# Kernel tuning notes

Measured on AMD Instinct MI355X. Metric: run time of the kernel, lower is better.

Reference implementation:

```python
"""Hybrid bidirectional encoder trunk (4 layers) applied to two request groups with shared weights.

Inputs:
  x_prompt (BATCH, SEQ, D_MODEL), x_sample (DEC_BATCH, DEC_SEQ, D_MODEL), plus learned parameters
  (per-layer parameters are stacked along a leading DEPTH axis).
Outputs:
  (y_prompt (BATCH, SEQ, D_MODEL), y_sample (DEC_BATCH, DEC_SEQ, D_MODEL)).

Per layer (pre-RMSNorm, plain residual adds):
  h = h + 1/2 * SwiGLU_1(norm(h))
  u = norm(h); p = u @ w_in   (one combined projection -> q | k | v | conv B | conv C | conv x | gate_attn | gate_conv)
  a = GQA(q, k, v) with per-head RMS-normed q/k and 2-D axial rotary, bidirectional, 128-query blocks -> @ w_o_attn
  c = (B * dwconv3(C * x_conv)) @ w_o_conv
  h = h + (sigmoid(gate_attn) * a + sigmoid(gate_conv) * c) @ w_merge
  h = h + 1/2 * SwiGLU_2(norm(h))
16 learned meta tokens are prepended before layer 1 and dropped after the final RMSNorm.
"""
import jax, jax.numpy as jnp
from jax import lax
import numpy as np

D_MODEL = 1024
BATCH = 4
SEQ = 4096
DEPTH = 4
DEC_BATCH = 16
DEC_SEQ = 2048

N_META = 16
GRID_W = 64
HEAD_DIM = 64
N_Q_HEADS = 16
N_KV_HEADS = 4
Q_PER_KV = N_Q_HEADS // N_KV_HEADS
ATTN_WIDTH = N_Q_HEADS * HEAD_DIM
KV_WIDTH = N_KV_HEADS * HEAD_DIM
CONV_WIDTH = D_MODEL
CONV_K = 3
D_FF = 2816
Q_BLOCK = 128
ROPE_BASE = 10000.0
NORM_EPS = 1e-6
ROPE_HALF = HEAD_DIM // 2
IN_WIDTH = ATTN_WIDTH + 2 * KV_WIDTH + 3 * CONV_WIDTH + 2 * D_MODEL


def rmsnorm(x, g):
    xf = x.astype(jnp.float32)
    y = xf * lax.rsqrt(jnp.mean(xf * xf, axis=-1, keepdims=True) + NORM_EPS)
    return (y * g.astype(jnp.float32)).astype(x.dtype)


def swiglu(x, w_gate, w_up, w_down):
    return (jax.nn.silu(x @ w_gate) * (x @ w_up)) @ w_down


def axial_angles(n_tok):
    """Rotary cos/sin for meta tokens + grid tokens. Returns 4 arrays of shape (N_META + n_tok, ROPE_HALF // 2)."""
    rows = n_tok // GRID_W
    row = jnp.repeat(jnp.arange(rows, dtype=jnp.float32), GRID_W)
    col = jnp.tile(jnp.arange(GRID_W, dtype=jnp.float32), rows)
    meta_row = jnp.full((N_META,), -1.0, dtype=jnp.float32)
    meta_col = jnp.arange(N_META, dtype=jnp.float32)
    row = jnp.concatenate([meta_row, row])
    col = jnp.concatenate([meta_col, col])
    inv_freq = ROPE_BASE ** (-jnp.arange(0, ROPE_HALF, 2, dtype=jnp.float32) / ROPE_HALF)
    ang_r = row[:, None] * inv_freq[None, :]
    ang_c = col[:, None] * inv_freq[None, :]
    return jnp.cos(ang_r), jnp.sin(ang_r), jnp.cos(ang_c), jnp.sin(ang_c)


def rope_rotate(x, cos, sin):
    x1, x2 = jnp.split(x, 2, axis=-1)
    c = cos[None, :, None, :]
    s = sin[None, :, None, :]
    return jnp.concatenate([x1 * c - x2 * s, x2 * c + x1 * s], axis=-1)


def axial_rope(x, angles):
    cos_r, sin_r, cos_c, sin_c = angles
    xf = x.astype(jnp.float32)
    out = jnp.concatenate([rope_rotate(xf[..., :ROPE_HALF], cos_r, sin_r),
                           rope_rotate(xf[..., ROPE_HALF:], cos_c, sin_c)], axis=-1)
    return out.astype(x.dtype)


def blocked_gqa(q, k, v):
    """q: (B, L, Hkv, G, hd) pre-scaled; k, v: (B, L, Hkv, hd). Bidirectional over all L keys.
    Meta-token queries form their own leading block; the real tokens are swept in Q_BLOCK-query blocks."""
    b, l = q.shape[0], q.shape[1]

    def attend(qb):
        s = jnp.einsum('bqkgd,bskd->bkgqs', qb, k).astype(jnp.float32)
        p = jax.nn.softmax(s, axis=-1).astype(v.dtype)
        return jnp.einsum('bkgqs,bskd->bqkgd', p, v)

    meta_out = attend(q[:, :N_META])
    real = q[:, N_META:]
    n_blk = real.shape[1] // Q_BLOCK
    blocks = real.reshape(b, n_blk, Q_BLOCK, N_KV_HEADS, Q_PER_KV, HEAD_DIM).transpose(1, 0, 2, 3, 4, 5)
    out = lax.map(attend, blocks)
    out = out.transpose(1, 0, 2, 3, 4, 5).reshape(b, n_blk * Q_BLOCK, N_KV_HEADS, Q_PER_KV, HEAD_DIM)
    return jnp.concatenate([meta_out, out], axis=1).reshape(b, l, ATTN_WIDTH)


def centred_dwconv(x, w, bias):
    xp = jnp.pad(x, ((0, 0), (1, 1), (0, 0)))
    return w[0] * xp[:, :-2] + w[1] * xp[:, 1:-1] + w[2] * xp[:, 2:] + bias


def token_mixer(u, angles, w_in, conv_w, conv_b, q_norm, k_norm, w_o_attn, w_o_conv, w_merge):
    b, l, _ = u.shape
    p = u @ w_in
    splits = np.cumsum([ATTN_WIDTH, KV_WIDTH, KV_WIDTH, CONV_WIDTH, CONV_WIDTH, CONV_WIDTH, D_MODEL])
    q, k, v, cb, cc, cx, g_attn, g_conv = jnp.split(p, splits, axis=-1)
    q = q.reshape(b, l, N_Q_HEADS, HEAD_DIM)
    k = k.reshape(b, l, N_KV_HEADS, HEAD_DIM)
    v = v.reshape(b, l, N_KV_HEADS, HEAD_DIM)
    q = axial_rope(rmsnorm(q, q_norm), angles) * (HEAD_DIM ** -0.5)
    k = axial_rope(rmsnorm(k, k_norm), angles)
    q = q.reshape(b, l, N_KV_HEADS, Q_PER_KV, HEAD_DIM)
    a = blocked_gqa(q, k, v) @ w_o_attn
    c = (cb * centred_dwconv(cc * cx, conv_w, conv_b)) @ w_o_conv
    merged = jax.nn.sigmoid(g_attn) * a + jax.nn.sigmoid(g_conv) * c
    return merged @ w_merge


def trunk(x, meta_tokens, ffn1_norm, ffn1_w_gate, ffn1_w_up, ffn1_w_down, mix_norm, w_in, conv_w,
          conv_b, q_norm, k_norm, w_o_attn, w_o_conv, w_merge, ffn2_norm, ffn2_w_gate, ffn2_w_up,
          ffn2_w_down, final_norm):
    b, n_tok, _ = x.shape
    meta = jnp.broadcast_to(meta_tokens.astype(x.dtype)[None], (b, N_META, D_MODEL))
    h = jnp.concatenate([meta, x], axis=1)
    angles = axial_angles(n_tok)
    for i in range(DEPTH):
        h = h + 0.5 * swiglu(rmsnorm(h, ffn1_norm[i]), ffn1_w_gate[i], ffn1_w_up[i], ffn1_w_down[i])
        h = h + token_mixer(rmsnorm(h, mix_norm[i]), angles, w_in[i], conv_w[i], conv_b[i], q_norm[i],
                            k_norm[i], w_o_attn[i], w_o_conv[i], w_merge[i])
        h = h + 0.5 * swiglu(rmsnorm(h, ffn2_norm[i]), ffn2_w_gate[i], ffn2_w_up[i], ffn2_w_down[i])
    h = rmsnorm(h, final_norm)
    return h[:, N_META:]


def setup_inputs(seed: int = 0) -> dict:
    key = jax.random.key(seed)
    ks = jax.random.split(key, 24)

    def nrm(k, shape, scale):
        return jax.random.normal(k, shape, dtype=jnp.float32) * scale

    def gain(k, shape):
        return 1.0 + nrm(k, shape, 0.01)

    return {
        "x_prompt": nrm(ks[0], (BATCH, SEQ, D_MODEL), 1.0),
        "x_sample": nrm(ks[1], (DEC_BATCH, DEC_SEQ, D_MODEL), 1.0),
        "meta_tokens": nrm(ks[2], (N_META, D_MODEL), 1.0),
        "ffn1_norm": gain(ks[3], (DEPTH, D_MODEL)),
        "ffn1_w_gate": nrm(ks[4], (DEPTH, D_MODEL, D_FF), D_MODEL ** -0.5),
        "ffn1_w_up": nrm(ks[5], (DEPTH, D_MODEL, D_FF), D_MODEL ** -0.5),
        "ffn1_w_down": nrm(ks[6], (DEPTH, D_FF, D_MODEL), D_FF ** -0.5),
        "mix_norm": gain(ks[7], (DEPTH, D_MODEL)),
        "w_in": nrm(ks[8], (DEPTH, D_MODEL, IN_WIDTH), D_MODEL ** -0.5),
        "conv_w": nrm(ks[9], (DEPTH, CONV_K, CONV_WIDTH), CONV_K ** -0.5),
        "conv_b": nrm(ks[10], (DEPTH, CONV_WIDTH), 0.01),
        "q_norm": gain(ks[11], (DEPTH, HEAD_DIM)),
        "k_norm": gain(ks[12], (DEPTH, HEAD_DIM)),
        "w_o_attn": nrm(ks[13], (DEPTH, ATTN_WIDTH, D_MODEL), ATTN_WIDTH ** -0.5),
        "w_o_conv": nrm(ks[14], (DEPTH, CONV_WIDTH, D_MODEL), CONV_WIDTH ** -0.5),
        "w_merge": nrm(ks[15], (DEPTH, D_MODEL, D_MODEL), D_MODEL ** -0.5),
        "ffn2_norm": gain(ks[16], (DEPTH, D_MODEL)),
        "ffn2_w_gate": nrm(ks[17], (DEPTH, D_MODEL, D_FF), D_MODEL ** -0.5),
        "ffn2_w_up": nrm(ks[18], (DEPTH, D_MODEL, D_FF), D_MODEL ** -0.5),
        "ffn2_w_down": nrm(ks[19], (DEPTH, D_FF, D_MODEL), D_FF ** -0.5),
        "final_norm": gain(ks[20], (D_MODEL,)),
    }


def reference(x_prompt, x_sample, meta_tokens, ffn1_norm, ffn1_w_gate, ffn1_w_up, ffn1_w_down, mix_norm,
              w_in, conv_w, conv_b, q_norm, k_norm, w_o_attn, w_o_conv, w_merge, ffn2_norm, ffn2_w_gate,
              ffn2_w_up, ffn2_w_down, final_norm):
    y_prompt = trunk(x_prompt, meta_tokens, ffn1_norm, ffn1_w_gate, ffn1_w_up, ffn1_w_down, mix_norm, w_in,
                     conv_w, conv_b, q_norm, k_norm, w_o_attn, w_o_conv, w_merge, ffn2_norm, ffn2_w_gate,
                     ffn2_w_up, ffn2_w_down, final_norm)
    y_sample = trunk(x_sample, meta_tokens, ffn1_norm, ffn1_w_gate, ffn1_w_up, ffn1_w_down, mix_norm, w_in,
                     conv_w, conv_b, q_norm, k_norm, w_o_attn, w_o_conv, w_merge, ffn2_norm, ffn2_w_gate,
                     ffn2_w_up, ffn2_w_down, final_norm)
    return (y_prompt, y_sample)
```

## Files before the change

kernel.hip:

```cpp
#include <hip/hip_runtime.h>
#include <hip/hip_cooperative_groups.h>
#include <hip/hip_bf16.h>
#include <cstdio>
#include <cstdint>
#include <cmath>
namespace cg = cooperative_groups;
namespace pg8 {
#define PG8_LAS __attribute__((address_space(3)))
typedef unsigned short bf16_t;
typedef short bf16x8 __attribute__((ext_vector_type(8)));
typedef float f32x4 __attribute__((ext_vector_type(4)));
typedef unsigned u32x4 __attribute__((ext_vector_type(4)));
constexpr int BM = 256, BK = 64, HALF = 128, HTB = HALF * BK * 2  , STAGE_BYTES = 8 * HTB, NXCD = 8, WGM = 8;

__host__ __device__ __forceinline__ int lds_byte(int r, int c) { const int st = (r >> 4) * 2 + (c >> 5), rr = r & 15, cc = c & 31, ob = rr * 64 + cc * 2; return st * 1024 + (ob ^ (((ob >> 9) & 1) << 5)); }
__host__ __device__ __forceinline__ void stage_rc(int b, int& R, int& C) { const int st = b / 1024, sb = b % 1024, swz = sb ^ (((sb >> 9) & 1) << 5); R = (st >> 1) * 16 + swz / 64; C = (st & 1) * 32 + (swz % 64) / 2; }
__host__ __device__ __forceinline__ int perm32(int rho) { const int n = rho >> 4, i = rho & 15; return 8 * (i >> 2) + 4 * n + (i & 3); }

struct Unit { int pm, pn, sub; };
struct Gemm { const bf16_t* A; const bf16_t* Bt; int M, N, K; };

struct StaticOrder {
    int nM, nN, nwg, G, c;
    __host__ __device__ void init(int M, int N, int G_, int c_) { nM = M / BM; nN = N / BM; nwg = nM * nN; G = G_; c = c_; }
// ... 284 lines not shown
    SBAR(); \
    GAPB(o[0]=__builtin_amdgcn_mfma_f32_32x32x16_bf16(PAF(0),VFR(0),o[0],0,0,0), C0,0); \
    GAPB(o[1]=__builtin_amdgcn_mfma_f32_32x32x16_bf16(PAF(0),VFR(4),o[1],0,0,0), C0,4); \
    KRD(GL,0); GAPB(o[0]=__builtin_amdgcn_mfma_f32_32x32x16_bf16(PAF(1),VFR(1),o[0],0,0,0), C0,8); \
    KRD(GL,1); GAPB(o[1]=__builtin_amdgcn_mfma_f32_32x32x16_bf16(PAF(1),VFR(5),o[1],0,0,0), C0,12); \
    KRD(GL,2); GAPB(o[0]=__builtin_amdgcn_mfma_f32_32x32x16_bf16(PAF(2),VFR(2),o[0],0,0,0), C1,0); \
    KRD(GL,3); GAPB(o[1]=__builtin_amdgcn_mfma_f32_32x32x16_bf16(PAF(2),VFR(6),o[1],0,0,0), C1,4); \
    GAPB(o[0]=__builtin_amdgcn_mfma_f32_32x32x16_bf16(PAF(3),VFR(3),o[0],0,0,0), C1,8); \
    GAPB(o[1]=__builtin_amdgcn_mfma_f32_32x32x16_bf16(PAF(3),VFR(7),o[1],0,0,0), C1,12); \
    }while(0)
  int t=1;
  #undef CMASK
  #define CMASK(P0,P1,t) do{}while(0)
  for(;t+5<NT;t+=2){
    STEP(pB0,pB1,pA0,pA1,t,true,true,true);     WAIT_BAR(2); RESC(); ROT();
    STEP(pA0,pA1,pB0,pB1,t+1,true,true,true);   WAIT_BAR(2); RESC(); ROT();
  }
  #undef CMASK
  #define CMASK(P0,P1,t) do{ if((t)>=NT-2)kmask(P0,P1,L-64*(t),hi);}while(0)
  #define ENDW(tt) do{ if((tt)+3<NT){WAIT_BAR(2);} else if((tt)+2<NT){WAIT_BAR(1);} else {WAIT_BAR(0);} }while(0)
  for(;t+1<NT;t+=2){
    STEP(pB0,pB1,pA0,pA1,t,(t+3<NT),(t+1<NT),(t+1<NT));       ENDW(t);   RESC(); ROT();
    STEP(pA0,pA1,pB0,pB1,t+1,(t+4<NT),(t+2<NT),(t+2<NT));     ENDW(t+1); RESC(); ROT();
  }
  STEP(pB0,pB1,pA0,pA1,NT-1,false,false,false); RESC();
  { float sacc=pB0[0]+pB0[1]; _Pragma("unroll") for(int r=2;r<16;++r)sacc+=pB0[r]; _Pragma("unroll") for(int r=0;r<16;++r)sacc+=pB1[r]; l_reg+=sacc;
    pw0=(u32x4){PKW(pB0,0),PKW(pB0,2),PKW(pB0,4),PKW(pB0,6)};pw1=(u32x4){PKW(pB0,8),PKW(pB0,10),PKW(pB0,12),PKW(pB0,14)};pw2=(u32x4){PKW(pB1,0),PKW(pB1,2),PKW(pB1,4),PKW(pB1,6)};pw3=(u32x4){PKW(pB1,8),PKW(pB1,10),PKW(pB1,12),PKW(pB1,14)};
    SBAR(); pv(o,vb0+sl_cur,PAF(0),PAF(1),PAF(2),PAF(3)); }
  #undef PKW
  #undef PAF
  #undef VFR
  #undef PIN
  #undef MX3
  #undef GAPA
  #undef GAPB
  #undef EX
  #undef VRD
  #undef KRD
  #undef STEP
  #undef ENDW
  {auto rr=__builtin_amdgcn_permlane32_swap(__float_as_uint(l_reg),__float_as_uint(l_reg),false,false);l_reg=__uint_as_float(rr[0])+__uint_as_float(rr[1]);}
  if(hi==0)wsf[32+r32]=l_reg;asm volatile("s_waitcnt lgkmcnt(0)":::"memory");
  float rli[16];
  #pragma unroll
  for(int r=0;r<16;++r)rli[r]=__builtin_amdgcn_rcpf(wsf[32+crow(r,hi)]);
  bf16*Ow=O+(rowbase+q0+rh*QBLK)*QP+(4*kvh+qh)*D;
  { bf16*stg=(bf16*)(shm+LDS_OST)+wid*2048;
    #pragma unroll
    for(int r=0;r<16;++r){const int orow=crow(r,hi);
      #pragma unroll
      for(int d0=0;d0<2;++d0)stg[orow*64+d0*32+r32]=__float2bfloat16(o[d0][r]*rli[r]);}
    asm volatile("s_waitcnt lgkmcnt(0)":::"memory");
    #pragma unroll
    for(int i=0;i<4;++i){const int row=i*8+(lane>>3),ch=lane&7; const u32x4 v=*(const u32x4*)(stg+row*64+ch*8); if(q0+rh*QBLK+row<L)ATTN_STORE16(Ow+(long)row*QP+ch*8,v);} }
  asm volatile("s_waitcnt lgkmcnt(0)\n\ts_barrier":::"memory");
  #undef DMA_K
  #undef DMA_V
  #undef CMASK
  #undef START
  #undef RESC
  #undef ROT
}
constexpr int ATTN_LDS_BYTES=LDS_BYTES;
#undef SBAR
#undef WAIT_BAR
}
constexpr int DM = 1024, FF = 2816, NLAYER = 4;
constexpr int LP = 4112, LS = 2064, NSEQ_P = 4, NSEQ_S = 16, ROWS_P = NSEQ_P * LP  , T_ROWS = ROWS_P + NSEQ_S * LS  ;
constexpr int TPAD = 49664, NMT = TPAD / 256;
constexpr int NWIN = 4608;
constexpr float NORM_EPS = 1e-6f;
constexpr float QSCALE = 0.125f * 1.4426950408889634f;
constexpr int ATT_UNITS_P = NSEQ_P * 4 * 65, ATT_UNITS_S = NSEQ_S * 4 * 33, ATT_UNITS = ATT_UNITS_P + ATT_UNITS_S;

constexpr size_t MiB = 1u << 20;
constexpr int CW_BAR = 4096;
constexpr size_t WS_CTL = 0;
constexpr size_t WS_ROPE = MiB / 4;
constexpr size_t WS_HMETA = 3 * MiB / 2;
constexpr size_t WS_SSQ = 3 * MiB;
constexpr size_t WS_W = 8 * MiB;
constexpr size_t W_GU1 = 0, W_D1 = W_GU1 + (size_t)5632 * 1024 * 2, W_IN = W_D1 + (size_t)1024 * 2816 * 2, W_GC = W_IN + (size_t)NWIN * 1024 * 2, W_OC = W_GC + 2 * MiB,
                 W_GA = W_OC + 2 * MiB, W_OA = W_GA + 2 * MiB, W_M = W_OA + 2 * MiB, W_GU2 = W_M + 2 * MiB, W_D2 = W_GU2 + (size_t)5632 * 1024 * 2, W_END = W_D2 + (size_t)1024 * 2816 * 2;
constexpr size_t WS_HB = 64 * MiB;
constexpr size_t ROWB = (size_t)TPAD * 1024 * 2;
constexpr size_t WS_BIG = WS_HB + 98 * MiB;
constexpr size_t WS_Q = WS_BIG, WS_K = WS_Q + ROWB, WS_V = WS_K + ROWB / 4, WS_CB = WS_V + ROWB / 4, WS_Z = WS_CB + ROWB, WS_END = WS_Z + ROWB;
constexpr size_t WS_HID = WS_BIG;
constexpr size_t WS_SCR = WS_K;
static_assert((CW_BAR + 3456) * 4 <= (int)WS_ROPE && WS_ROPE + (size_t)LP * 64 * 4 <= WS_HMETA && WS_HMETA + (size_t)20 * 16 * 1024 * 4 <= WS_SSQ && WS_SSQ + (size_t)TPAD * 16 * 4 <= WS_W, "d_ws map (small regions)");
static_assert(W_END <= 56 * MiB && ROWB <= 98 * MiB && (size_t)TPAD * FF * 2 <= WS_END - WS_BIG && 256 * 131072 <= ROWB / 2, "d_ws map");

constexpr int RING_BYTES = 131072, MISC_OFF = RING_BYTES + 320, PTAB_OFF = RING_BYTES + 1024, LDS_BYTES = 147456;
constexpr int NWAVES = 8;

#define GAS __attribute__((address_space(1)))
#define LAS __attribute__((address_space(3)))
typedef unsigned short bf16;
typedef unsigned v4u __attribute__((ext_vector_type(4)));
typedef float f32x4 __attribute__((ext_vector_type(4)));
__device__ __forceinline__ unsigned f2bf(float f) { unsigned u = __builtin_bit_cast(unsigned, f); return (u + 0x7fffu + ((u >> 16) & 1u)) >> 16; }
__device__ __forceinline__ unsigned pk2(float lo, float hi) { return pg8::cvt_pk_bf16(lo, hi); }
__device__ __forceinline__ float bflo(unsigned u) { return __builtin_bit_cast(float, u << 16); }
__device__ __forceinline__ float bfhi(unsigned u) { return __builtin_bit_cast(float, u & 0xffff0000u); }
__device__ __forceinline__ float wave_sum(float v) {
#pragma unroll
    for (int o = 1; o < 64; o <<= 1) v += __shfl_xor(v, o);
    return v;
}
__device__ __forceinline__ void rowinfo(int r, int& pos, int& L) {
    if (r < ROWS_P) { L = LP; pos = r % LP; } else if (r < T_ROWS) { L = LS; pos = (r - ROWS_P) % LS; } else { L = 1 << 30; pos = 0; }
}
__device__ __forceinline__ float sigmoidf_(float x) { return __builtin_amdgcn_rcpf(1.0f + __builtin_amdgcn_exp2f(-1.4426950408889634f * x)); }

struct PlainOrder : pg8::StaticOrder {
    const char* A; const char* Bt; size_t tstep;
    __device__ __forceinline__ const char* aptr(const pg8::Unit& u) const { return A + (size_t)u.pm * tstep; }
    __device__ __forceinline__ const char* bptr(const pg8::Unit& u) const { return Bt + (size_t)u.pn * tstep; }
};
struct ChainOrder {
    pg8::StaticOrder base; const char* A[4]; const char* B[4]; size_t tstep;
    __device__ __forceinline__ bool next(int i, pg8::Unit& u) const { if (!base.next(i >> 2, u)) return false; u.sub = i & 3; return true; }
    __device__ __forceinline__ const char* aptr(const pg8::Unit& u) const { const char* p = u.sub == 0 ? A[0] : u.sub == 1 ? A[1] : u.sub == 2 ? A[2] : A[3]; return p + (size_t)u.pm * tstep; }
    __device__ __forceinline__ const char* bptr(const pg8::Unit& u) const { const char* p = u.sub == 0 ? B[0] : u.sub == 1 ? B[1] : u.sub == 2 ? B[2] : B[3]; return p + (size_t)u.pn * tstep; }
    __device__ __forceinline__ void a_ready(const pg8::Unit&) const {}
    __device__ __forceinline__ void done(const pg8::Unit&) const {}
};

using pg8::f32x4; using pg8::u32x4; using pg8::Unit; using pg8::bf16_t;
typedef f32x4 Acc[2][2][4][2];
__device__ __forceinline__ u32x4 pack8(const f32x4 a, const f32x4 b) { u32x4 w; w.x = pk2(a[0], a[1]); w.y = pk2(a[2], a[3]); w.z = pk2(b[0], b[1]); w.w = pk2(b[2], b[3]); return w; }
__device__ __forceinline__ void unpack8(const u32x4 w, f32x4& a, f32x4& b) { a = (f32x4){bflo(w.x), bfhi(w.x), bflo(w.y), bfhi(w.y)}; b = (f32x4){bflo(w.z), bfhi(w.z), bflo(w.w), bfhi(w.w)}; }
__device__ __forceinline__ float rstd_of(const float* ssq, int row) { const f32x4* p = (const f32x4*)(ssq + (size_t)row * 16); const f32x4 a = p[0], b = p[1], c = p[2], d = p[3];
    const float s = (((a[0] + a[1]) + (a[2] + a[3])) + ((b[0] + b[1]) + (b[2] + b[3]))) + (((c[0] + c[1]) + (c[2] + c[3])) + ((d[0] + d[1]) + (d[2] + d[3])));
    return __builtin_amdgcn_rsqf(s * (1.0f / DM) + NORM_EPS); }

struct EpiSwiGLU {
    static constexpr bool PERM = true, AFTER_DRAIN = false;
    bf16_t* hid; const float* ssq;
    __device__ __forceinline__ void operator()(const Acc& acc, const Unit& u, int wr, int wc, int fr, int fq) const {
#pragma unroll
        for (int ai = 0; ai < 2; ++ai)
#pragma unroll
            for (int m = 0; m < 4; ++m) {
                const int row = u.pm * 256 + ai * 128 + wr * 64 + m * 16 + fr; const float rs = rstd_of(ssq, row);
                f32x4 o[2];
#pragma unroll
                for (int n = 0; n < 2; ++n)
#pragma unroll
                    for (int e = 0; e < 4; ++e) { const float g = acc[ai][0][m][n][e] * rs, up = acc[ai][1][m][n][e] * rs; o[n][e] = g * sigmoidf_(g) * up; }
                *(u32x4*)(hid + (size_t)row * FF + u.pn * 128 + wc * 32 + 8 * fq) = pack8(o[0], o[1]);
            }
    }
};
struct EpiResid {
    static constexpr bool PERM = true, AFTER_DRAIN = false;
    bf16_t* hb; float* ssq_out; float scale;
    __device__ __forceinline__ void operator()(const Acc& acc, const Unit& u, int wr, int wc, int fr, int fq) const {
#pragma unroll
        for (int ai = 0; ai < 2; ++ai)
#pragma unroll
            for (int m = 0; m < 4; ++m) {
                const int row = u.pm * 256 + ai * 128 + wr * 64 + m * 16 + fr; const bool ok = row < T_ROWS;
                float ss = 0.f;
                if (ok) {
                    bf16_t* bp = hb + (size_t)row * DM + u.pn * 256 + wc * 32 + 8 * fq;
#pragma unroll
// ... 108 lines not shown
#pragma unroll
    for (int j = 0; j < 4; ++j) { const int n = (lane >> 3) + 8 * j; const int ns = permqk ? (16 * ((n >> 2) & 1) + 4 * (n >> 3) + (n & 3)) : n; const LAS float* s = scr + (8 * c) * 33 + ns;
        v4u o; o.x = pk2(s[0 * 33], s[1 * 33]); o.y = pk2(s[2 * 33], s[3 * 33]); o.z = pk2(s[4 * 33], s[5 * 33]); o.w = pk2(s[6 * 33], s[7 * 33]);
        *(GAS v4u*)(WT + (size_t)(nrow0 + n) * K + k0 + 8 * c) = o; }
    asm volatile("s_waitcnt lgkmcnt(0)" ::: "memory");
}
#define RLX_AGENT __ATOMIC_RELAXED, __HIP_MEMORY_SCOPE_AGENT
#define XB_TMO      128
#define XB_XCNT(j)  (256  + 64 * (j))
#define XB_XSUB(j)  (1280 + 64 * (j))
#define XB_XGEN(j)  (2304 + 64 * (j))
#define XB_TOP      3328
#define XB_TOPGEN   3392
#define XCD_BAR_WORDS 3456
#define XB_SPIN_CAP (1u << 18)

__device__ __forceinline__ unsigned xb_ld(unsigned* p)              { return __hip_atomic_load(p, __ATOMIC_RELAXED, __HIP_MEMORY_SCOPE_AGENT); }
__device__ __forceinline__ unsigned xb_add(unsigned* p, unsigned v) { return __hip_atomic_fetch_add(p, v, __ATOMIC_RELAXED, __HIP_MEMORY_SCOPE_AGENT); }
__device__ __forceinline__ unsigned xb_xcc_id() { return (unsigned)__builtin_amdgcn_s_getreg((3 << 11) | 20) & 0xFu; }
#define XB_SPIN(cond, bar) do { unsigned _sp = 0; while (cond) { __builtin_amdgcn_s_sleep(1); \
    if ((++_sp & 255u) == 0u) { if (xb_ld(&(bar)[XB_TMO])) break; if (_sp > XB_SPIN_CAP) { atomicAdd(&(bar)[XB_TMO], 1u); break; } } } } while (0)

struct XcdBarrier {
    unsigned* bar; unsigned x;
    volatile LAS unsigned* st;
};

__device__ __forceinline__ XcdBarrier xcd_barrier_post(unsigned* bar, volatile LAS unsigned* st) {
    XcdBarrier b; b.bar = bar; b.x = xb_xcc_id(); b.st = st;
    if (threadIdx.x == 0) (void)xb_add(&bar[XB_XCNT(b.x)], 1u);
    return b;
}
__device__ __forceinline__ void xcd_barrier_complete(unsigned* bar, unsigned x, unsigned& nloc, unsigned& nx) {
    const unsigned G = gridDim.x * gridDim.y * gridDim.z;
    unsigned sum, cnt, mine, sp = 0u;
    for (;;) {
        sum = 0u; cnt = 0u; mine = 0u;
#pragma unroll
        for (unsigned j = 0; j < 16; ++j) { const unsigned c = xb_ld(&bar[XB_XCNT(j)]); sum += c; cnt += (c > 0u) ? 1u : 0u; mine = (j == x) ? c : mine; }
        if (sum == G) break;
        __builtin_amdgcn_s_sleep(1);
        if ((++sp & 255u) == 0u) { if (xb_ld(&bar[XB_TMO])) break; if (sp > XB_SPIN_CAP) { atomicAdd(&bar[XB_TMO], 1u); break; } }
    }
    nloc = mine > 0u ? mine : 1u; nx = cnt > 0u ? cnt : 1u;
}

__device__ __forceinline__ void xcd_barrier(const XcdBarrier& b) {
    asm volatile("s_waitcnt vmcnt(0)" ::: "memory");
    __syncthreads();
    if (threadIdx.x == 0) {
        unsigned* bar = b.bar;
        __builtin_amdgcn_s_waitcnt(0);
        unsigned nloc = b.st[0], nx = b.st[1];
        if (nloc == 0u) { xcd_barrier_complete(bar, b.x, nloc, nx); b.st[0] = nloc; b.st[1] = nx; }
        const unsigned old = xb_add(&bar[XB_XSUB(b.x)], 1u);
        const unsigned gen = old / nloc;
        if (old + 1u == (gen + 1u) * nloc) {
            __builtin_amdgcn_fence(__ATOMIC_RELEASE, "agent");
            asm volatile("s_waitcnt vmcnt(0)" ::: "memory");
            const unsigned og = xb_add(&bar[XB_TOP], 1u);
            const unsigned tg = og / nx;
            if (og + 1u == (tg + 1u) * nx) xb_add(&bar[XB_TOPGEN], 1u);
            else XB_SPIN(xb_ld(&bar[XB_TOPGEN]) == tg, bar);
            __builtin_amdgcn_fence(__ATOMIC_ACQUIRE, "agent");
            xb_add(&bar[XB_XGEN(b.x)], 1u);
            asm volatile("s_waitcnt vmcnt(0)" ::: "memory");
        } else {
            XB_SPIN(xb_ld(&bar[XB_XGEN(b.x)]) == gen, bar);
            __builtin_amdgcn_fence(__ATOMIC_ACQUIRE, "agent");
            asm volatile("s_waitcnt vmcnt(0)" ::: "memory");
        }
    }
    __syncthreads();
}
struct Args { const float* in[21]; float* out; unsigned char* ws; int ph_lo, ph_hi; };
struct PT {
    volatile LAS unsigned long long* t;
    __device__ __forceinline__ unsigned long long get(int i) const { const unsigned long long v = t[i]; const unsigned lo = __builtin_amdgcn_readfirstlane((unsigned)v), hi = __builtin_amdgcn_readfirstlane((unsigned)(v >> 32)); return ((unsigned long long)hi << 32) | lo; }
    __device__ __forceinline__ const float* in(int i) const { return (const float*)(const GAS float*)get(i); }
    __device__ __forceinline__ float* out() const { return (float*)(GAS float*)get(21); }
    __device__ __forceinline__ unsigned char* ws() const { return (unsigned char*)(GAS unsigned char*)get(22); }
};

__device__ __forceinline__ void convert_layer(const PT a, unsigned char* ws, int l, LAS unsigned char* lds, int gw, int NGW, int wave, int lane) {
    LAS float* scr = (LAS float*)(lds + wave * 16384);
    bf16* W = (bf16*)(ws + WS_W);
    const size_t ffo = (size_t)l * DM * FF, sqo = (size_t)l * DM * DM;
    const float* win = a.in(8) + (size_t)l * DM * 6656; const float* mixg = a.in(7) + l * DM;
    for (int it = gw; it < 13312; it += NGW) {
        int r = it;
        if (r < 2816) { const int kb = r / 176, nb = r % 176, pn = nb >> 3, t = nb & 7; const float* src = (t >> 2) ? a.in(5) + ffo : a.in(4) + ffo;
            cvt_item(src, FF, 128 * pn + 32 * (t & 3), a.in(3) + l * DM, false, (bf16*)((char*)W + W_GU1), 1024, nb * 32, kb * 64, scr, lane); continue; } r -= 2816;
        if (r < 1408) { const int kb = r / 32, nb = r % 32; cvt_item(a.in(6) + ffo, DM, nb * 32, nullptr, false, (bf16*)((char*)W + W_D1), FF, nb * 32, kb * 64, scr, lane); continue; } r -= 1408;
        if (r < 2304) { const int kb = r / 144, nb = r % 144, pn = nb >> 3, t = nb & 7; int n0; bool pq = false;
            if (pn < 4) { n0 = 64 * (4 * pn + (t & 3)) + 32 * (t >> 2); pq = true; }
            else if (pn == 4) { n0 = 1024 + 64 * (t & 3) + 32 * (t >> 2); pq = true; }
            else if (pn == 5) n0 = 1280 + 32 * t;
            else if (pn < 10) n0 = 1536 + 256 * (pn - 6) + 32 * t;
            else n0 = ((t >> 2) ? 3584 : 2560) + 128 * (pn - 10) + 32 * (t & 3);
            cvt_item(win, 6656, n0, mixg, pq, (bf16*)((char*)W + W_IN), 1024, nb * 32, kb * 64, scr, lane); continue; } r -= 2304;
        if (r < 2560) { const int seg = r / 512, q = r % 512, kb = q / 32, nb = q % 32;
            const float* src; int ns, n0; const float* gn = nullptr; size_t dst;
            if (seg == 0) { src = win; ns = 6656; n0 = 5632 + nb * 32; gn = mixg; dst = W_GC; }
            else if (seg == 1) { src = a.in(14) + sqo; ns = DM; n0 = nb * 32; dst = W_OC; }
            else if (seg == 2) { src = win; ns = 6656; n0 = 4608 + nb * 32; gn = mixg; dst = W_GA; }
            else if (seg == 3) { src = a.in(13) + sqo; ns = DM; n0 = nb * 32; dst = W_OA; }
            else { src = a.in(15) + sqo; ns = DM; n0 = nb * 32; dst = W_M; }
            cvt_item(src, ns, n0, gn, false, (bf16*)((char*)W + dst), 1024, nb * 32, kb * 64, scr, lane); continue; } r -= 2560;
        if (r < 2816) { const int kb = r / 176, nb = r % 176, pn = nb >> 3, t = nb & 7; const float* src = (t >> 2) ? a.in(18) + ffo : a.in(17) + ffo;
            cvt_item(src, FF, 128 * pn + 32 * (t & 3), a.in(16) + l * DM, false, (bf16*)((char*)W + W_GU2), 1024, nb * 32, kb * 64, scr, lane); continue; } r -= 2816;
        { const int kb = r / 32, nb = r % 32; cvt_item(a.in(19) + ffo, DM, nb * 32, nullptr, false, (bf16*)((char*)W + W_D2), FF, nb * 32, kb * 64, scr, lane); }
    }
}

__device__ __forceinline__ void prologue(const PT a, unsigned char* ws, int tid, int wave, int lane, int bid, int G) {
    const int gtid = bid * 512 + tid, GT = G * 512, gw = bid * NWAVES + wave, NGW = G * NWAVES;
    float* ssq = (float*)(ws + WS_SSQ); bf16* hb = (bf16*)(ws + WS_HB); float* rope = (float*)(ws + WS_ROPE);
    for (int i = gtid; i < (TPAD - T_ROWS) * 16; i += GT) ssq[(size_t)T_ROWS * 16 + i] = 0.f;
    for (int i = gtid; i < (TPAD - T_ROWS) * DM / 8; i += GT) ((v4u*)(hb + (size_t)T_ROWS * DM))[i] = (v4u){0u, 0u, 0u, 0u};
    if (gtid < 64) ((unsigned*)(ws + WS_CTL))[gtid] = 0u;
    for (int i = gtid; i < LP * 32; i += GT) {
        const int pos = i >> 5, axis = (i >> 4) & 1, f = i & 15;
        float coord; if (pos < 16) coord = axis ? (float)pos : -1.0f; else { const int t = pos - 16; coord = axis ? (float)(t & 63) : (float)(t >> 6); }
        const float inv = powf(10000.0f, -(float)f * (1.0f / 16.0f)); const float ang = coord * inv;
        float s, c; sincosf(ang, &s, &c);
        rope[((pos * 2 + axis) * 2 + 0) * 16 + f] = c; rope[((pos * 2 + axis) * 2 + 1) * 16 + f] = s;
    }
    for (int r = gw; r < T_ROWS; r += NGW) {
        int pos, L; rowinfo(r, pos, L);
        const float* src;
        if (pos < 16) src = a.in(2) + (size_t)pos * DM;
        else if (r < ROWS_P) src = a.in(0) + ((size_t)(r / LP) * 4096 + pos - 16) * DM;
        else src = a.in(1) + ((size_t)((r - ROWS_P) / LS) * 2048 + pos - 16) * DM;
        f32x4 v[4]; float s = 0.f;
        unsigned long long* o8 = (unsigned long long*)(hb + (size_t)r * DM) + lane;
#pragma unroll
        for (int j = 0; j < 4; ++j) { v[j] = ((const f32x4*)src)[lane + 64 * j];
            const unsigned lo = pk2(v[j][0], v[j][1]), hi = pk2(v[j][2], v[j][3]); o8[64 * j] = (unsigned long long)lo | ((unsigned long long)hi << 32);
            const float a0 = bflo(lo), a1 = bfhi(lo), a2 = bflo(hi), a3 = bfhi(hi); s += (a0 * a0 + a1 * a1) + (a2 * a2 + a3 * a3); }
        s = wave_sum(s);
        if (lane < 16) ssq[(size_t)r * 16 + lane] = lane == 0 ? s : 0.f;
    }
}

__device__ __forceinline__ void conv_phase(const PT a, unsigned char* ws, int l, int tid, int bid, int G) {
    bf16* cb = (bf16*)(ws + WS_CB); const bf16* z = (const bf16*)(ws + WS_Z);
    const float* cw = a.in(9) + (size_t)l * 3 * DM; const float* cbias = a.in(10) + (size_t)l * DM;
    const int chunk = tid & 127, sub = tid >> 7, c0 = chunk * 8;
    f32x4 w0[2], w1[2], w2[2], bb[2];
#pragma unroll
    for (int h = 0; h < 2; ++h) { w0[h] = *(const f32x4*)(cw + c0 + 4 * h); w1[h] = *(const f32x4*)(cw + DM + c0 + 4 * h); w2[h] = *(const f32x4*)(cw + 2 * DM + c0 + 4 * h); bb[h] = *(const f32x4*)(cbias + c0 + 4 * h); }
    const int nstrip = (T_ROWS + 63) / 64;
    for (int strip = bid; strip < nstrip; strip += G) {
        const int r0 = strip * 64 + sub * 16;
#pragma unroll 4
        for (int i = 0; i < 16; ++i) {
            const int r = r0 + i; if (r >= T_ROWS) break;
            int pos, L; rowinfo(r, pos, L);
            const u32x4 zero = (u32x4){0u, 0u, 0u, 0u};
            const u32x4 zc = *(const u32x4*)(z + (size_t)r * DM + c0);
            const u32x4 zp = pos > 0 ? *(const u32x4*)(z + (size_t)(r - 1) * DM + c0) : zero;
            const u32x4 zn = pos < L - 1 ? *(const u32x4*)(z + (size_t)(r + 1) * DM + c0) : zero;
            u32x4* cp = (u32x4*)(cb + (size_t)r * DM + c0); const u32x4 cv = *cp;
            f32x4 p0, p1, c0v, c1v, n0, n1, b0, b1; unpack8(zp, p0, p1); unpack8(zc, c0v, c1v); unpack8(zn, n0, n1); unpack8(cv, b0, b1);
            const f32x4 o0 = b0 * (w0[0] * p0 + w1[0] * c0v + w2[0] * n0 + bb[0]), o1 = b1 * (w0[1] * p1 + w1[1] * c1v + w2[1] * n1 + bb[1]);
            *cp = pack8(o0, o1);
        }
    }
}

__device__ __forceinline__ void attention_phase(const PT a, unsigned char* ws, int l, unsigned char* lds_generic, int tid) {
    using abf = attn_body::bf16;
    const abf* Q = (const abf*)(ws + WS_Q); const abf* K = (const abf*)(ws + WS_K); const abf* V = (const abf*)(ws + WS_V); abf* O = (abf*)(ws + WS_Q);
    unsigned* ctr = (unsigned*)(ws + WS_CTL) + l;
    volatile unsigned* slot = (volatile unsigned*)(lds_generic + MISC_OFF);
    for (;;) {
        if (tid == 0) *slot = atomicAdd(ctr, 1u);
        __syncthreads();
        const int u = (int)__builtin_amdgcn_readfirstlane(*slot);
        if (u >= ATT_UNITS) break;
        int tidu = tid; asm volatile("" : "+v"(tidu));
        if (u < ATT_UNITS_P) { const int s = u / 260, rem = u - s * 260, kvh = rem / 65, qblk = rem - kvh * 65;
            attn_body::attn_unit<8, LP, 66>((long)s * LP, kvh, qblk, Q, K, V, O, (char*)lds_generic, tidu); }
        else { const int u2 = u - ATT_UNITS_P, s = u2 / 132, rem = u2 - s * 132, kvh = rem / 33, qblk = rem - kvh * 33;
            attn_body::attn_unit<8, LS, 34>((long)ROWS_P + (long)s * LS, kvh, qblk, Q, K, V, O, (char*)lds_generic, tidu); }
    }
}

__device__ __forceinline__ void final_phase(const PT a, unsigned char* ws, int wave, int lane, int bid, int G) {
    const int gw = bid * NWAVES + wave, NGW = G * NWAVES;
    const float* ssq = (const float*)(ws + WS_SSQ); const bf16* hb = (const bf16*)(ws + WS_HB); float* out = a.out();
    f32x4 g[4];
#pragma unroll
    for (int j = 0; j < 4; ++j) g[j] = ((const f32x4*)a.in(20))[lane + 64 * j];
    for (int r = gw; r < T_ROWS; r += NGW) {
        int pos, L; rowinfo(r, pos, L); if (pos < 16) continue;
        float* p = r < ROWS_P ? out + ((size_t)(r / LP) * 4096 + pos - 16) * DM : out + (size_t)NSEQ_P * 4096 * DM + ((size_t)((r - ROWS_P) / LS) * 2048 + pos - 16) * DM;
        const float rs = rstd_of(ssq, r);
        const unsigned long long* i8 = (const unsigned long long*)(hb + (size_t)r * DM) + lane;
#pragma unroll
        for (int j = 0; j < 4; ++j) { const unsigned long long w = i8[64 * j]; const unsigned lo = (unsigned)w, hi = (unsigned)(w >> 32);
            const f32x4 v = (f32x4){bflo(lo), bfhi(lo), bflo(hi), bfhi(hi)}; ((f32x4*)p)[lane + 64 * j] = v * rs * g[j]; }
    }
}

constexpr int NSTEPS = 2 + 9 * NLAYER;

template <int STEP>
__device__ __forceinline__ void run_step(const PT pt, unsigned char* lds, cg::grid_group& grid, XcdBarrier& bar, const int ph_lo, const int ph_hi) {
#ifdef MAX_STEP
    if (STEP >= MAX_STEP && STEP != NSTEPS - 1) return;
#endif
    if (STEP < ph_lo || STEP >= ph_hi) return;
    if (STEP > ph_lo) {
        if (STEP == ph_lo + 1) {
            asm volatile("s_waitcnt vmcnt(0)" ::: "memory"); grid.sync();
            bar = xcd_barrier_post((unsigned*)(pt.ws() + WS_CTL) + CW_BAR, (volatile LAS unsigned*)((LAS unsigned char*)lds + MISC_OFF + 32));
        } else xcd_barrier(bar);
#ifdef DUP_SYNC
        xcd_barrier(bar); xcd_barrier(bar);
#endif
    }
    LAS unsigned char* l3 = (LAS unsigned char*)lds;
    int tid = threadIdx.x; asm volatile("" : "+v"(tid));
    int bid = blockIdx.x; asm volatile("" : "+s"(bid));
    int G = gridDim.x; asm volatile("" : "+s"(G));
    unsigned char* ws = pt.ws();
    const int lane = tid & 63, wave = __builtin_amdgcn_readfirstlane(tid >> 6);
    const int gw = bid * NWAVES + wave, NGW = G * NWAVES;
    float* ssq = (float*)(ws + WS_SSQ);
    bf16_t* hb = (bf16_t*)(ws + WS_HB);
    if constexpr (STEP == 0) { prologue(pt, ws, tid, wave, lane, bid, G); }
    else if constexpr (STEP == NSTEPS - 1) { final_phase(pt, ws, wave, lane, bid, G); }
    else {
        constexpr int l = (STEP - 1) / 9, ph = (STEP - 1) % 9;
        if constexpr (ph == 0) {
#ifndef NO_CVT
            convert_layer(pt, ws, l, l3, gw, NGW, wave, lane);
#ifdef DUP_CVT
            __syncthreads();
            convert_layer(pt, ws, l, l3, gw, NGW, wave, lane);
#endif
#endif
            __syncthreads();
        } else if constexpr (ph == 1 || ph == 7) {
            constexpr int f = ph == 7;
            PlainOrder S; S.init(TPAD, 2 * FF, G, bid); S.A = (const char*)hb; S.Bt = (const char*)(ws + WS_W + (f ? W_GU2 : W_GU1)); S.tstep = (size_t)256 * 1024 * 2;
            pg8::Gemm g{nullptr, nullptr, TPAD, 2 * FF, 1024};
            EpiSwiGLU E{(bf16_t*)(ws + WS_HID), ssq};
#ifndef NO_GU
            pg8::gemm_phase<EpiSwiGLU, PlainOrder, true, true>(l3, g, S, E, tid);
#ifdef DUP_GU
            __syncthreads();
            pg8::gemm_phase<EpiSwiGLU, PlainOrder, true, true>(l3, g, S, E, tid);
#endif
#endif
        } else if constexpr (ph == 2 || ph == 6 || ph == 8) {
            constexpr int f = ph == 8; constexpr int K = ph == 6 ? 1024 : FF;
            PlainOrder S; S.init(TPAD, DM, G, bid);
            S.A = ph == 6 ? (const char*)(ws + WS_Z) : (const char*)(ws + WS_HID);
            S.Bt = (const char*)(ws + WS_W + (ph == 6 ? W_M : (f ? W_D2 : W_D1))); S.tstep = (size_t)256 * K * 2;
            pg8::Gemm g{nullptr, nullptr, TPAD, DM, K};
            EpiResid E{hb, ssq, ph == 6 ? 1.0f : 0.5f};
#ifndef NO_RES
            pg8::gemm_phase<EpiResid, PlainOrder, true, true>(l3, g, S, E, tid);
#endif
        } else if constexpr (ph == 3) {
            PlainOrder S; S.init(TPAD, NWIN, G, bid); S.A = (const char*)hb; S.Bt = (const char*)(ws + WS_W + W_IN); S.tstep = (size_t)256 * 1024 * 2;
            pg8::Gemm g{nullptr, nullptr, TPAD, NWIN, 1024};
            EpiWin E{(bf16_t*)(ws + WS_Q), (bf16_t*)(ws + WS_K), (bf16_t*)(ws + WS_V), (bf16_t*)(ws + WS_CB), (bf16_t*)(ws + WS_Z), ssq,
                     (const float*)(ws + WS_ROPE), pt.in(11) + l * 64, pt.in(12) + l * 64};
#ifndef NO_WIN
            pg8::gemm_phase<EpiWin, PlainOrder, true, true>(l3, g, S, E, tid);
#ifdef DUP_WIN
            __syncthreads();
            pg8::gemm_phase<EpiWin, PlainOrder, true, true>(l3, g, S, E, tid);
#endif
#endif
        } else if constexpr (ph == 4) {
#ifndef NO_CONV
            conv_phase(pt, ws, l, tid, bid, G);
#endif
#ifndef NO_ATT
            attention_phase(pt, ws, l, lds, tid);
#endif
        } else {
            ChainOrder S; S.base.init(TPAD, DM, G, bid); S.tstep = (size_t)256 * 1024 * 2;
            S.A[0] = (const char*)hb; S.A[1] = (const char*)(ws + WS_CB); S.A[2] = (const char*)hb; S.A[3] = (const char*)(ws + WS_Q);
            S.B[0] = (const char*)(ws + WS_W + W_GC); S.B[1] = (const char*)(ws + WS_W + W_OC); S.B[2] = (const char*)(ws + WS_W + W_GA); S.B[3] = (const char*)(ws + WS_W + W_OA);
            pg8::Gemm g{nullptr, nullptr, TPAD, DM, 1024};
            EpiMerge E{(bf16_t*)(ws + WS_Z), (u32x4*)(ws + WS_SCR + (size_t)bid * 131072), ssq, tid};
#ifndef NO_MERGE
            pg8::gemm_phase<EpiMerge, ChainOrder, true, true>(l3, g, S, E, tid);
#ifdef DUP_MERGE
            __syncthreads();
            pg8::gemm_phase<EpiMerge, ChainOrder, true, true>(l3, g, S, E, tid);
#endif
#endif
        }
    }
}
template <int STEP>
__device__ __forceinline__ void run_from(const PT pt, unsigned char* lds, cg::grid_group& grid, XcdBarrier& bar, const int ph_lo, const int ph_hi) {
    run_step<STEP>(pt, lds, grid, bar, ph_lo, ph_hi);
    if constexpr (STEP + 1 < NSTEPS) run_from<STEP + 1>(pt, lds, grid, bar, ph_lo, ph_hi);
}

__global__ void __launch_bounds__(NWAVES * 64, 2) mega_fwd(Args args) {
    extern __shared__ __attribute__((aligned(16))) unsigned char lds[];
    cg::grid_group grid = cg::this_grid();
    PT pt; pt.t = (volatile LAS unsigned long long*)((LAS unsigned char*)lds + PTAB_OFF);
    if (threadIdx.x == 0) {
#pragma unroll
        for (int i = 0; i < 21; ++i) pt.t[i] = (unsigned long long)args.in[i];
        pt.t[21] = (unsigned long long)args.out; pt.t[22] = (unsigned long long)args.ws;
    }
    if (threadIdx.x < 8) ((volatile LAS unsigned*)((LAS unsigned char*)lds + MISC_OFF + 32))[threadIdx.x] = 0u;
    const int ph_lo = args.ph_lo, ph_hi = args.ph_hi;
    if (blockIdx.x == 0) { unsigned* bw = (unsigned*)(args.ws + WS_CTL) + CW_BAR; for (int i = threadIdx.x; i < XCD_BAR_WORDS; i += NWAVES * 64) bw[i] = 0u; }
    __syncthreads();
    XcdBarrier bar; bar.bar = nullptr; bar.x = 0; bar.st = nullptr;
    run_from<0>(pt, lds, grid, bar, ph_lo, ph_hi);
}

#ifndef LAUNCH_PER_STEP
#define LAUNCH_PER_STEP 0
#endif
extern "C" void kernel_launch(void* const* d_in, const int* in_sizes, int n_in, void* d_out, int out_size, void* d_ws, size_t ws_size, hipStream_t stream) {
    static int grid = 0;
    if (grid == 0) {
        if (n_in != 21 || ws_size < WS_END) { fprintf(stderr, "kernel_launch: need 21 inputs and >= %zu bytes of workspace; got %d, %zu\n", (size_t)WS_END, n_in, ws_size); grid = -1; return; }
        int dev = 0, cus = 0, per_cu = 0;
        hipGetDevice(&dev); hipDeviceGetAttribute(&cus, hipDeviceAttributeMultiprocessorCount, dev);
        if (hipFuncSetAttribute((const void*)mega_fwd, hipFuncAttributeMaxDynamicSharedMemorySize, LDS_BYTES) != hipSuccess) { fprintf(stderr, "kernel_launch: hipFuncSetAttribute failed\n"); grid = -1; return; }
        if (hipOccupancyMaxActiveBlocksPerMultiprocessor(&per_cu, (const void*)mega_fwd, NWAVES * 64, LDS_BYTES) != hipSuccess || per_cu < 1) per_cu = 1;
        (void)hipGetLastError();
        grid = cus * per_cu;
    }
    if (grid < 0) return;
    Args a{};
    for (int i = 0; i < 21; ++i) a.in[i] = (const float*)d_in[i];
    a.out = (float*)d_out; a.ws = (unsigned char*)d_ws;
#if LAUNCH_PER_STEP
    for (int s = 0; s < NSTEPS; ++s) { a.ph_lo = s; a.ph_hi = s + 1; void* kargs[] = {&a}; hipLaunchCooperativeKernel((void*)mega_fwd, dim3(grid), dim3(NWAVES * 64), kargs, LDS_BYTES, stream); }
#else
    a.ph_lo = 0; a.ph_hi = NSTEPS; void* kargs[] = {&a};
    hipError_t e = hipLaunchCooperativeKernel((void*)mega_fwd, dim3(grid), dim3(NWAVES * 64), kargs, LDS_BYTES, stream);
    if (e != hipSuccess) fprintf(stderr, "cooperative launch failed: %s (grid %d)\n", hipGetErrorString(e), grid);
#endif
}
```

Before: 14.97 ms.

## Double-buffer layer weights and convert next layer's weights in residual-GEMM tails

The separate per-layer weight-conversion phase and its grid barrier are removed. Converted bf16 weights are now double-buffered by layer parity, and the next layer's conversion is split into three chunks. Each chunk is claimed dynamically through atomic counters by workgroups that finish the three residual GEMM phases early, so it fills load-imbalance tails. Layer 0 is converted in the prologue. This costs extra workspace, shifts the hidden-state buffer offset, and relies on the counters being zeroed at launch.

```diff
diff --git a/kernel.hip b/kernel.hip
--- a/kernel.hip
+++ b/kernel.hip
@@ -390,7 +390,8 @@
 constexpr size_t WS_W = 8 * MiB;
 constexpr size_t W_GU1 = 0, W_D1 = W_GU1 + (size_t)5632 * 1024 * 2, W_IN = W_D1 + (size_t)1024 * 2816 * 2, W_GC = W_IN + (size_t)NWIN * 1024 * 2, W_OC = W_GC + 2 * MiB,
                  W_GA = W_OC + 2 * MiB, W_OA = W_GA + 2 * MiB, W_M = W_OA + 2 * MiB, W_GU2 = W_M + 2 * MiB, W_D2 = W_GU2 + (size_t)5632 * 1024 * 2, W_END = W_D2 + (size_t)1024 * 2816 * 2;
-constexpr size_t WS_HB = 64 * MiB;
+constexpr size_t WBUF = 56 * MiB;
+constexpr size_t WS_HB = 120 * MiB;
 constexpr size_t ROWB = (size_t)TPAD * 1024 * 2;
 constexpr size_t WS_BIG = WS_HB + 98 * MiB;
 constexpr size_t WS_Q = WS_BIG, WS_K = WS_Q + ROWB, WS_V = WS_K + ROWB / 4, WS_CB = WS_V + ROWB / 4, WS_Z = WS_CB + ROWB, WS_END = WS_Z + ROWB;
@@ -665,23 +666,23 @@
     __device__ __forceinline__ unsigned char* ws() const { return (unsigned char*)(GAS unsigned char*)get(22); }
 };
 
-__device__ __forceinline__ void convert_layer(const PT a, unsigned char* ws, int l, LAS unsigned char* lds, int gw, int NGW, int wave, int lane) {
+__device__ __forceinline__ void cvt_one(const PT a, unsigned char* ws, int l, LAS unsigned char* lds, int it, int wave, int lane) {
     LAS float* scr = (LAS float*)(lds + wave * 16384);
-    bf16* W = (bf16*)(ws + WS_W);
+    bf16* W = (bf16*)(ws + WS_W + (size_t)(l & 1) * WBUF);
     const size_t ffo = (size_t)l * DM * FF, sqo = (size_t)l * DM * DM;
     const float* win = a.in(8) + (size_t)l * DM * 6656; const float* mixg = a.in(7) + l * DM;
-    for (int it = gw; it < 13312; it += NGW) {
+    {
         int r = it;
         if (r < 2816) { const int kb = r / 176, nb = r % 176, pn = nb >> 3, t = nb & 7; const float* src = (t >> 2) ? a.in(5) + ffo : a.in(4) + ffo;
-            cvt_item(src, FF, 128 * pn + 32 * (t & 3), a.in(3) + l * DM, false, (bf16*)((char*)W + W_GU1), 1024, nb * 32, kb * 64, scr, lane); continue; } r -= 2816;
-        if (r < 1408) { const int kb = r / 32, nb = r % 32; cvt_item(a.in(6) + ffo, DM, nb * 32, nullptr, false, (bf16*)((char*)W + W_D1), FF, nb * 32, kb * 64, scr, lane); continue; } r -= 1408;
+            cvt_item(src, FF, 128 * pn + 32 * (t & 3), a.in(3) + l * DM, false, (bf16*)((char*)W + W_GU1), 1024, nb * 32, kb * 64, scr, lane); return; } r -= 2816;
+        if (r < 1408) { const int kb = r / 32, nb = r % 32; cvt_item(a.in(6) + ffo, DM, nb * 32, nullptr, false, (bf16*)((char*)W + W_D1), FF, nb * 32, kb * 64, scr, lane); return; } r -= 1408;
         if (r < 2304) { const int kb = r / 144, nb = r % 144, pn = nb >> 3, t = nb & 7; int n0; bool pq = false;
             if (pn < 4) { n0 = 64 * (4 * pn + (t & 3)) + 32 * (t >> 2); pq = true; }
             else if (pn == 4) { n0 = 1024 + 64 * (t & 3) + 32 * (t >> 2); pq = true; }
             else if (pn == 5) n0 = 1280 + 32 * t;
             else if (pn < 10) n0 = 1536 + 256 * (pn - 6) + 32 * t;
             else n0 = ((t >> 2) ? 3584 : 2560) + 128 * (pn - 10) + 32 * (t & 3);
-            cvt_item(win, 6656, n0, mixg, pq, (bf16*)((char*)W + W_IN), 1024, nb * 32, kb * 64, scr, lane); continue; } r -= 2304;
+            cvt_item(win, 6656, n0, mixg, pq, (bf16*)((char*)W + W_IN), 1024, nb * 32, kb * 64, scr, lane); return; } r -= 2304;
         if (r < 2560) { const int seg = r / 512, q = r % 512, kb = q / 32, nb = q % 32;
             const float* src; int ns, n0; const float* gn = nullptr; size_t dst;
             if (seg == 0) { src = win; ns = 6656; n0 = 5632 + nb * 32; gn = mixg; dst = W_GC; }
@@ -689,13 +690,25 @@
             else if (seg == 2) { src = win; ns = 6656; n0 = 4608 + nb * 32; gn = mixg; dst = W_GA; }
             else if (seg == 3) { src = a.in(13) + sqo; ns = DM; n0 = nb * 32; dst = W_OA; }
             else { src = a.in(15) + sqo; ns = DM; n0 = nb * 32; dst = W_M; }
-            cvt_item(src, ns, n0, gn, false, (bf16*)((char*)W + dst), 1024, nb * 32, kb * 64, scr, lane); continue; } r -= 2560;
+            cvt_item(src, ns, n0, gn, false, (bf16*)((char*)W + dst), 1024, nb * 32, kb * 64, scr, lane); return; } r -= 2560;
         if (r < 2816) { const int kb = r / 176, nb = r % 176, pn = nb >> 3, t = nb & 7; const float* src = (t >> 2) ? a.in(18) + ffo : a.in(17) + ffo;
-            cvt_item(src, FF, 128 * pn + 32 * (t & 3), a.in(16) + l * DM, false, (bf16*)((char*)W + W_GU2), 1024, nb * 32, kb * 64, scr, lane); continue; } r -= 2816;
+            cvt_item(src, FF, 128 * pn + 32 * (t & 3), a.in(16) + l * DM, false, (bf16*)((char*)W + W_GU2), 1024, nb * 32, kb * 64, scr, lane); return; } r -= 2816;
         { const int kb = r / 32, nb = r % 32; cvt_item(a.in(19) + ffo, DM, nb * 32, nullptr, false, (bf16*)((char*)W + W_D2), FF, nb * 32, kb * 64, scr, lane); }
     }
 }
 
+constexpr int CVT_ITEMS = 13312;
+__device__ __forceinline__ void convert_static(const PT a, unsigned char* ws, int l, LAS unsigned char* lds, int gw, int NGW, int wave, int lane) {
+    for (int it = gw; it < CVT_ITEMS; it += NGW) cvt_one(a, ws, l, lds, it, wave, lane);
+}
+__device__ __forceinline__ void convert_dynamic(const PT a, unsigned char* ws, int l, LAS unsigned char* lds, unsigned* ctr, int lo, int hi, int wave, int lane) {
+    for (;;) {
+        unsigned b = 0; if (lane == 0) b = atomicAdd(ctr, 4u);
+        const int base = lo + (int)__builtin_amdgcn_readfirstlane(b);
+        if (base >= hi) break;
+        for (int k = 0; k < 4; ++k) { if (base + k < hi) cvt_one(a, ws, l, lds, base + k, wave, lane); }
+    }
+}
 __device__ __forceinline__ void prologue(const PT a, unsigned char* ws, int tid, int wave, int lane, int bid, int G) {
     const int gtid = bid * 512 + tid, GT = G * 512, gw = bid * NWAVES + wave, NGW = G * NWAVES;
     float* ssq = (float*)(ws + WS_SSQ); bf16* hb = (bf16*)(ws + WS_HB); float* rope = (float*)(ws + WS_ROPE);
@@ -752,10 +765,10 @@
     }
 }
 
-__device__ __forceinline__ void attention_phase(const PT a, unsigned char* ws, int l, unsigned char* lds_generic, int tid) {
+__device__ __forceinline__ void attention_phase(const PT a, unsigned char* ws, int l, unsigned char* lds_generic, int tid, bool dry = false) {
     using abf = attn_body::bf16;
-    const abf* Q = (const abf*)(ws + WS_Q); const abf* K = (const abf*)(ws + WS_K); const abf* V = (const abf*)(ws + WS_V); abf* O = (abf*)(ws + WS_Q);
-    unsigned* ctr = (unsigned*)(ws + WS_CTL) + l;
+    const abf* Q = (const abf*)(ws + WS_Q); const abf* K = (const abf*)(ws + WS_K); const abf* V = (const abf*)(ws + WS_V); abf* O = dry ? (abf*)(ws + WS_END + MiB) : (abf*)(ws + WS_Q);
+    unsigned* ctr = (unsigned*)(ws + WS_CTL) + l + (dry ? 8 : 0);
     volatile unsigned* slot = (volatile unsigned*)(lds_generic + MISC_OFF);
     for (;;) {
         if (tid == 0) *slot = atomicAdd(ctr, 1u);
@@ -787,7 +800,7 @@
     }
 }
 
-constexpr int NSTEPS = 2 + 9 * NLAYER;
+constexpr int NSTEPS = 2 + 8 * NLAYER;
 
 template <int STEP>
 __device__ __forceinline__ void run_step(const PT pt, unsigned char* lds, cg::grid_group& grid, XcdBarrier& bar, const int ph_lo, const int ph_hi) {
@@ -813,22 +826,15 @@
     const int gw = bid * NWAVES + wave, NGW = G * NWAVES;
     float* ssq = (float*)(ws + WS_SSQ);
     bf16_t* hb = (bf16_t*)(ws + WS_HB);
-    if constexpr (STEP == 0) { prologue(pt, ws, tid, wave, lane, bid, G); }
+    if constexpr (STEP == 0) { prologue(pt, ws, tid, wave, lane, bid, G); convert_static(pt, ws, 0, l3, gw, NGW, wave, lane); __syncthreads(); }
     else if constexpr (STEP == NSTEPS - 1) { final_phase(pt, ws, wave, lane, bid, G); }
     else {
-        constexpr int l = (STEP - 1) / 9, ph = (STEP - 1) % 9;
+        constexpr int l = (STEP - 1) / 8, ph = (STEP - 1) % 8 + 1;
+        unsigned char* wl = ws + WS_W + (size_t)(l & 1) * WBUF;
         if constexpr (ph == 0) {
-#ifndef NO_CVT
-            convert_layer(pt, ws, l, l3, gw, NGW, wave, lane);
-#ifdef DUP_CVT
-            __syncthreads();
-            convert_layer(pt, ws, l, l3, gw, NGW, wave, lane);
-#endif
-#endif
-            __syncthreads();
         } else if constexpr (ph == 1 || ph == 7) {
             constexpr int f = ph == 7;
-            PlainOrder S; S.init(TPAD, 2 * FF, G, bid); S.A = (const char*)hb; S.Bt = (const char*)(ws + WS_W + (f ? W_GU2 : W_GU1)); S.tstep = (size_t)256 * 1024 * 2;
+            PlainOrder S; S.init(TPAD, 2 * FF, G, bid); S.A = (const char*)hb; S.Bt = (const char*)(wl + (f ? W_GU2 : W_GU1)); S.tstep = (size_t)256 * 1024 * 2;
             pg8::Gemm g{nullptr, nullptr, TPAD, 2 * FF, 1024};
             EpiSwiGLU E{(bf16_t*)(ws + WS_HID), ssq};
 #ifndef NO_GU
@@ -842,14 +848,19 @@
             constexpr int f = ph == 8; constexpr int K = ph == 6 ? 1024 : FF;
             PlainOrder S; S.init(TPAD, DM, G, bid);
             S.A = ph == 6 ? (const char*)(ws + WS_Z) : (const char*)(ws + WS_HID);
-            S.Bt = (const char*)(ws + WS_W + (ph == 6 ? W_M : (f ? W_D2 : W_D1))); S.tstep = (size_t)256 * K * 2;
+            S.Bt = (const char*)(wl + (ph == 6 ? W_M : (f ? W_D2 : W_D1))); S.tstep = (size_t)256 * K * 2;
             pg8::Gemm g{nullptr, nullptr, TPAD, DM, K};
             EpiResid E{hb, ssq, ph == 6 ? 1.0f : 0.5f};
 #ifndef NO_RES
             pg8::gemm_phase<EpiResid, PlainOrder, true, true>(l3, g, S, E, tid);
 #endif
+            if constexpr (l + 1 < NLAYER) {
+                constexpr int part = ph == 2 ? 0 : (ph == 6 ? 1 : 2); constexpr int lo = part * (CVT_ITEMS / 3), hi = part == 2 ? CVT_ITEMS : (part + 1) * (CVT_ITEMS / 3);
+                convert_dynamic(pt, ws, l + 1, l3, (unsigned*)(ws + WS_CTL) + 16 + 4 * l + part, lo, hi, wave, lane);
+                __syncthreads();
+            }
         } else if constexpr (ph == 3) {
-            PlainOrder S; S.init(TPAD, NWIN, G, bid); S.A = (const char*)hb; S.Bt = (const char*)(ws + WS_W + W_IN); S.tstep = (size_t)256 * 1024 * 2;
+            PlainOrder S; S.init(TPAD, NWIN, G, bid); S.A = (const char*)hb; S.Bt = (const char*)(wl + W_IN); S.tstep = (size_t)256 * 1024 * 2;
             pg8::Gemm g{nullptr, nullptr, TPAD, NWIN, 1024};
             EpiWin E{(bf16_t*)(ws + WS_Q), (bf16_t*)(ws + WS_K), (bf16_t*)(ws + WS_V), (bf16_t*)(ws + WS_CB), (bf16_t*)(ws + WS_Z), ssq,
                      (const float*)(ws + WS_ROPE), pt.in(11) + l * 64, pt.in(12) + l * 64};
@@ -864,13 +875,16 @@
 #ifndef NO_CONV
             conv_phase(pt, ws, l, tid, bid, G);
 #endif
+#ifdef DUP_ATT
+            attention_phase(pt, ws, l, lds, tid, true); __syncthreads();
+#endif
 #ifndef NO_ATT
             attention_phase(pt, ws, l, lds, tid);
 #endif
         } else {
             ChainOrder S; S.base.init(TPAD, DM, G, bid); S.tstep = (size_t)256 * 1024 * 2;
             S.A[0] = (const char*)hb; S.A[1] = (const char*)(ws + WS_CB); S.A[2] = (const char*)hb; S.A[3] = (const char*)(ws + WS_Q);
-            S.B[0] = (const char*)(ws + WS_W + W_GC); S.B[1] = (const char*)(ws + WS_W + W_OC); S.B[2] = (const char*)(ws + WS_W + W_GA); S.B[3] = (const char*)(ws + WS_W + W_OA);
+            S.B[0] = (const char*)(wl + W_GC); S.B[1] = (const char*)(wl + W_OC); S.B[2] = (const char*)(wl + W_GA); S.B[3] = (const char*)(wl + W_OA);
             pg8::Gemm g{nullptr, nullptr, TPAD, DM, 1024};
             EpiMerge E{(bf16_t*)(ws + WS_Z), (u32x4*)(ws + WS_SCR + (size_t)bid * 131072), ssq, tid};
 #ifndef NO_MERGE
```

Measured after the change: 14.92 ms. About the same (-0.4%).
